# Performance work log

Hardware: AMD Instinct MI355X
Metric: run time of the kernel (lower is better)

Reference implementation:

```python
"""Hybrid chunk-causal streaming-encoder trunk.

DEPTH layers, each one pre-RMSNorm mixer sub-layer with a residual add. The
normalised input goes through ONE combined input projection whose columns are
partitioned among three parallel branches:
  A) forgetting attention (FoX): softmax attention with a data-dependent
     cumulative log-forget-gate bias, per-frame causal, no rotary;
  B) Mamba-2 SSD: grouped B/C, causal depthwise conv on x|B|C, chunked scan,
     D skip, gated grouped RMSNorm with SiLU(z);
  C) differential attention: (softmax1 - lambda * softmax2) V with learned
     lambda, per-head RMSNorm, partial rotary (first quarter of head dims),
     block-causal chunk mask.
A and C carry their own SiLU gate path (Mamba-block widening); B uses its z.
Each branch is projected to D_MODEL, the three are merged by per-channel
sigmoid gates computed from the normalised input, then one output projection.
A final RMSNorm follows the last layer.

Input  x: (BATCH, SEQ, D_MODEL) float32
Output  : (BATCH, SEQ, D_MODEL)
"""
import math
import jax
import jax.numpy as jnp
from jax import lax
import numpy as np

D_MODEL = 1024
BATCH = 16
SEQ = 2048
DEPTH = 2

CHUNK = 64
Q_BLOCK = 128
N_BRANCH = 3
BRANCH_W = D_MODEL
EPS = 1e-6

FOX_HD = 64
FOX_HEADS = BRANCH_W // FOX_HD

SSM_HD = 64
SSM_HEADS = BRANCH_W // SSM_HD
SSM_W = SSM_HEADS * SSM_HD
SSM_GROUPS = 4
SSM_STATE = 128
SSM_CONV_K = 4
SSM_CONV_DIM = SSM_W + 2 * SSM_GROUPS * SSM_STATE

DIFF_HD = 64
DIFF_HEADS = BRANCH_W // (2 * DIFF_HD)
DIFF_QK_W = DIFF_HEADS * 2 * DIFF_HD
DIFF_V_W = DIFF_HEADS * 2 * DIFF_HD
ROPE_THETA = 500000.0
ROT_DIM = DIFF_HD // 4

SPLIT_SIZES = (
    BRANCH_W, BRANCH_W, BRANCH_W, FOX_HEADS, BRANCH_W,
    SSM_W, SSM_CONV_DIM, SSM_HEADS,
    DIFF_QK_W, DIFF_QK_W, DIFF_V_W, DIFF_V_W,
    N_BRANCH * D_MODEL,
)
N_IN = sum(SPLIT_SIZES)


def rmsnorm(x, w):
    x32 = x.astype(jnp.float32)
    y = x32 * lax.rsqrt(jnp.mean(x32 * x32, axis=-1, keepdims=True) + EPS)
    return (y * w.astype(jnp.float32)).astype(x.dtype)


def partial_rope(x, cos, sin):
    half = ROT_DIM // 2
    x1 = x[..., :half]
    x2 = x[..., half:ROT_DIM]
    rest = x[..., ROT_DIM:]
    rot = jnp.concatenate([x1 * cos - x2 * sin, x2 * cos + x1 * sin], axis=-1)
    return jnp.concatenate([rot.astype(x.dtype), rest], axis=-1)


def causal_depthwise_conv(u, w, b):
    y = lax.conv_general_dilated(
        u, w[:, None, :].astype(u.dtype), window_strides=(1,),
        padding=[(SSM_CONV_K - 1, 0)], dimension_numbers=('NWC', 'WIO', 'NWC'),
        feature_group_count=u.shape[-1])
    return y + b


def forgetting_attention(q, k, v, log_f):
    L = q.shape[2]
    F = jnp.cumsum(log_f, axis=-1)
    scale = q.shape[-1] ** -0.5
    outs = []
    for i in range(L // Q_BLOCK):
        q0, q1 = i * Q_BLOCK, (i + 1) * Q_BLOCK
        s = jnp.einsum('bhqd,bhkd->bhqk', q[:, :, q0:q1], k[:, :, :q1]).astype(jnp.float32) * scale
        s = s + F[:, :, q0:q1, None] - F[:, :, None, :q1]
        tq = jnp.arange(q0, q1)[:, None]
        tk = jnp.arange(q1)[None, :]
        s = jnp.where(tk <= tq, s, -jnp.inf)
        p = jax.nn.softmax(s, axis=-1).astype(v.dtype)
        outs.append(jnp.einsum('bhqk,bhkd->bhqd', p, v[:, :, :q1]))
    return jnp.concatenate(outs, axis=2)


def differential_attention(q, k, v, lam):
    L = q.shape[3]
    scale = q.shape[-1] ** -0.5
    outs = []
    for i in range(L // Q_BLOCK):
        q0, q1 = i * Q_BLOCK, (i + 1) * Q_BLOCK
        s = jnp.einsum('bhcqd,bhckd->bhcqk', q[:, :, :, q0:q1], k[:, :, :, :q1]).astype(jnp.float32) * scale
        cq = (jnp.arange(q0, q1) // CHUNK)[:, None]
        ck = (jnp.arange(q1) // CHUNK)[None, :]
        s = jnp.where(ck <= cq, s, -jnp.inf)
        p = jax.nn.softmax(s, axis=-1)
        a = (p[:, :, 0] - lam * p[:, :, 1]).astype(v.dtype)
        outs.append(jnp.einsum('bhqk,bhkd->bhqd', a, v[:, :, :q1]))
    return jnp.concatenate(outs, axis=2)


def ssd_scan(x, dt, a, b, c):
    bsz, L, H, P = x.shape
    G, N = b.shape[-2], b.shape[-1]
    nc = L // CHUNK
    hg = H // G
    x = x.reshape(bsz, nc, CHUNK, G, hg, P)
    dt = dt.reshape(bsz, nc, CHUNK, G, hg)
    b = b.reshape(bsz, nc, CHUNK, G, N)
    c = c.reshape(bsz, nc, CHUNK, G, N)
    xdt = x * dt[..., None].astype(x.dtype)
    a_cs = jnp.cumsum(dt * a.reshape(G, hg), axis=2)
    seg = a_cs[:, :, :, None] - a_cs[:, :, None, :]
    tril = jnp.tril(jnp.ones((CHUNK, CHUNK), dtype=bool))[:, :, None, None]
    decay = jnp.exp(jnp.where(tril, seg, -jnp.inf))
    cb = jnp.einsum('bclgn,bcsgn->bclsg', c, b)
    y_diag = jnp.einsum('bclsg,bclsgh,bcsghp->bclghp', cb, decay, xdt)
    decay_states = jnp.exp(a_cs[:, :, -1:] - a_cs)
    states = jnp.einsum('bcsgn,bcsgh,bcsghp->bcghpn', b, decay_states, xdt)
    chunk_decay = jnp.exp(a_cs[:, :, -1])

    def step(h, inp):
        st, dec = inp
        h_new = h * dec[..., None, None] + st
        return h_new, h

    init = jnp.zeros((bsz, G, hg, P, N), dtype=states.dtype)
    _, prev = lax.scan(step, init, (states.swapaxes(0, 1), chunk_decay.swapaxes(0, 1)))
    prev = prev.swapaxes(0, 1)
    y_off = jnp.einsum('bclgn,bcghpn,bclgh->bclghp', c, prev, jnp.exp(a_cs))
    return (y_diag + y_off).reshape(bsz, L, H, P)


def hybrid_layer(x, layer, norm_w, w_in, b_forget, conv_w, conv_b, dt_bias, a_log,
                 d_skip, ssm_norm_w, diff_lambda, subln_w, w_branch, w_out, cos, sin):
    bsz, L, _ = x.shape
    h = rmsnorm(x, norm_w)
    proj = jnp.einsum('bld,de->ble', h, w_in)
    split_points = np.cumsum(SPLIT_SIZES)[:-1].tolist()
    (fq, fk, fv, ff, fg, sz, sxbc, sdt, dq, dk, dv, dg, mg) = jnp.split(proj, split_points, axis=-1)

    def heads(t, n, d):
        return t.reshape(bsz, L, n, d).transpose(0, 2, 1, 3)
    log_f = jax.nn.log_sigmoid((ff + b_forget).astype(jnp.float32)).transpose(0, 2, 1)
    o_a = forgetting_attention(heads(fq, FOX_HEADS, FOX_HD), heads(fk, FOX_HEADS, FOX_HD),
                               heads(fv, FOX_HEADS, FOX_HD), log_f)
    y_a = o_a.transpose(0, 2, 1, 3).reshape(bsz, L, BRANCH_W) * jax.nn.silu(fg)

    xbc = jax.nn.silu(causal_depthwise_conv(sxbc, conv_w, conv_b))
    gn = SSM_GROUPS * SSM_STATE
    xs, bs, cs = jnp.split(xbc, [SSM_W, SSM_W + gn], axis=-1)
    dt = jax.nn.softplus((sdt + dt_bias).astype(jnp.float32))
    a = -jnp.exp(a_log.astype(jnp.float32))
    xh = xs.reshape(bsz, L, SSM_HEADS, SSM_HD)
    y = ssd_scan(xh, dt, a, bs.reshape(bsz, L, SSM_GROUPS, SSM_STATE),
                 cs.reshape(bsz, L, SSM_GROUPS, SSM_STATE))
    y = (y + xh * d_skip[:, None]).reshape(bsz, L, SSM_W)
    yg = (y * jax.nn.silu(sz)).reshape(bsz, L, SSM_GROUPS, SSM_W // SSM_GROUPS)
    y_b = rmsnorm(yg, jnp.ones((SSM_W // SSM_GROUPS,), jnp.float32)).reshape(bsz, L, SSM_W) * ssm_norm_w

    q = partial_rope(dq.reshape(bsz, L, DIFF_HEADS, 2, DIFF_HD), cos, sin).transpose(0, 2, 3, 1, 4)
    k = partial_rope(dk.reshape(bsz, L, DIFF_HEADS, 2, DIFF_HD), cos, sin).transpose(0, 2, 3, 1, 4)
    v = heads(dv, DIFF_HEADS, 2 * DIFF_HD)
    lam_init = 0.8 - 0.6 * math.exp(-0.3 * layer)
    lp = diff_lambda.astype(jnp.float32)
    lam = jnp.exp(jnp.sum(lp[0] * lp[1])) - jnp.exp(jnp.sum(lp[2] * lp[3])) + lam_init
    o_c = differential_attention(q, k, v, lam)
    o_c = rmsnorm(o_c, subln_w) * (1.0 - lam_init)
    y_c = o_c.transpose(0, 2, 1, 3).reshape(bsz, L, DIFF_V_W) * jax.nn.silu(dg)

    gates = jax.nn.sigmoid(mg).reshape(bsz, L, N_BRANCH, D_MODEL)
    branches = jnp.stack([y_a, y_b, y_c], axis=2)
    proj_br = jnp.einsum('blnw,nwd->blnd', branches, w_branch)
    merged = jnp.sum(gates * proj_br, axis=2)
    return x + jnp.einsum('bld,de->ble', merged, w_out)


def setup_inputs(seed: int = 0) -> dict:
    key = jax.random.key(seed)
    ks = jax.random.split(key, 16)
    f32 = jnp.float32
    x = jax.random.normal(ks[0], (BATCH, SEQ, D_MODEL), f32)
    norm_w = 1.0 + 0.02 * jax.random.normal(ks[1], (DEPTH, D_MODEL), f32)
    w_in = jax.random.normal(ks[2], (DEPTH, D_MODEL, N_IN), f32) * D_MODEL ** -0.5
    b_forget = jax.random.uniform(ks[3], (DEPTH, FOX_HEADS), f32, minval=1.0, maxval=4.0)
    conv_w = jax.random.normal(ks[4], (DEPTH, SSM_CONV_K, SSM_CONV_DIM), f32) * SSM_CONV_K ** -0.5
    conv_b = 0.01 * jax.random.normal(ks[5], (DEPTH, SSM_CONV_DIM), f32)
    dt0 = jnp.exp(jax.random.uniform(ks[6], (DEPTH, SSM_HEADS), f32,
                                     minval=math.log(1e-3), maxval=math.log(1e-1)))
    dt_bias = dt0 + jnp.log(-jnp.expm1(-dt0))
    a_log = jnp.log(jax.random.uniform(ks[7], (DEPTH, SSM_HEADS), f32, minval=1.0, maxval=16.0))
    d_skip = 1.0 + 0.02 * jax.random.normal(ks[8], (DEPTH, SSM_HEADS), f32)
    ssm_norm_w = 1.0 + 0.02 * jax.random.normal(ks[9], (DEPTH, SSM_W), f32)
    diff_lambda = 0.1 * jax.random.normal(ks[10], (DEPTH, 4, DIFF_HD), f32)
    subln_w = 1.0 + 0.02 * jax.random.normal(ks[11], (DEPTH, 2 * DIFF_HD), f32)
    w_branch = jax.random.normal(ks[12], (DEPTH, N_BRANCH, BRANCH_W, D_MODEL), f32) * BRANCH_W ** -0.5
    w_out = jax.random.normal(ks[13], (DEPTH, D_MODEL, D_MODEL), f32) * D_MODEL ** -0.5
    final_norm_w = 1.0 + 0.02 * jax.random.normal(ks[14], (D_MODEL,), f32)
    return {'x': x, 'norm_w': norm_w, 'w_in': w_in, 'b_forget': b_forget, 'conv_w': conv_w,
            'conv_b': conv_b, 'dt_bias': dt_bias, 'a_log': a_log, 'd_skip': d_skip,
            'ssm_norm_w': ssm_norm_w, 'diff_lambda': diff_lambda, 'subln_w': subln_w,
            'w_branch': w_branch, 'w_out': w_out, 'final_norm_w': final_norm_w}


def reference(x, norm_w, w_in, b_forget, conv_w, conv_b, dt_bias, a_log, d_skip,
              ssm_norm_w, diff_lambda, subln_w, w_branch, w_out, final_norm_w):
    L = x.shape[1]
    pos = jnp.arange(L, dtype=jnp.float32)
    inv_freq = ROPE_THETA ** (-jnp.arange(0, ROT_DIM, 2, dtype=jnp.float32) / ROT_DIM)
    ang = pos[:, None] * inv_freq[None, :]
    cos = jnp.cos(ang)[:, None, None, :]
    sin = jnp.sin(ang)[:, None, None, :]
    for layer in range(DEPTH):
        x = hybrid_layer(x, layer, norm_w[layer], w_in[layer], b_forget[layer], conv_w[layer],
                         conv_b[layer], dt_bias[layer], a_log[layer], d_skip[layer],
                         ssm_norm_w[layer], diff_lambda[layer], subln_w[layer],
                         w_branch[layer], w_out[layer], cos, sin)
    return rmsnorm(x, final_norm_w)
```

## Files before the change

### kernel.hip

```cpp
#include <hip/hip_runtime.h>
#include <hip/hip_cooperative_groups.h>
#include <cstdio>
#include <cstdint>
#include <cstddef>
#include <cmath>
namespace cg = cooperative_groups;
namespace pg8 {
#define PG8_LAS __attribute__((address_space(3)))
typedef unsigned short bf16_t;
typedef short bf16x8 __attribute__((ext_vector_type(8)));
typedef float f32x4 __attribute__((ext_vector_type(4)));
typedef unsigned u32x4 __attribute__((ext_vector_type(4)));
constexpr int BM = 256, BK = 64, HALF = 128, HTB = HALF * BK * 2  , STAGE_BYTES = 8 * HTB, NXCD = 8, WGM = 8;

__host__ __device__ __forceinline__ int lds_byte(int r, int c) { const int st = (r >> 4) * 2 + (c >> 5), rr = r & 15, cc = c & 31, ob = rr * 64 + cc * 2; return st * 1024 + (ob ^ (((ob >> 9) & 1) << 5)); }
__host__ __device__ __forceinline__ void stage_rc(int b, int& R, int& C) { const int st = b / 1024, sb = b % 1024, swz = sb ^ (((sb >> 9) & 1) << 5); R = (st >> 1) * 16 + swz / 64; C = (st & 1) * 32 + (swz % 64) / 2; }
__host__ __device__ __forceinline__ int perm32(int rho) { const int n = rho >> 4, i = rho & 15; return 8 * (i >> 2) + 4 * n + (i & 3); }

struct Unit { int pm, pn; };
struct Gemm { const bf16_t* A; const bf16_t* Bt; int M, N, K, lda; };

struct StaticOrder {
    int nM, nN, nwg, G, c;
    __host__ __device__ void init(int M, int N, int G_, int c_) { nM = M / BM; nN = N / BM; nwg = nM * nN; G = G_; c = c_; }
// ... 149 lines not shown
        for (int t = 0; t < nt; t += 2) {
            const bool last = (t == nt - 2);
            const char* a1 = cA + (size_t)(t + 1) * kstep;
            const char* a2 = last ? nA : cA + (size_t)(t + 2) * kstep; const char* b2 = last ? nB : cB + (size_t)(t + 2) * kstep;
            const char* a3 = a2 + kstep; const char* b3 = b2 + kstep;
            if (last && has_next) S.a_ready(nxt);
            if constexpr (SP2) {
            PG8_LDB(B0, 0, 0); PG8_LDB(B1, 0, 1); PG8_SCHED; PG8_LDA(At, 0, 0); PG8_STAGE(PG8_SA(1, 1), a1 + hstepA, voffA);
            PG8_WAIT_V(8); PG8_WAIT_L(0); PG8_BAR; PG8_MMA(0, 0, At, B0); PG8_MMA(0, 1, At, B1); PG8_BAR; PG8_SCHED;
            PG8_LDA(At, 0, 1); PG8_STAGE(PG8_SB(0, 0), b2, voffB); PG8_STAGE(PG8_SB(0, 1), b2 + hstepB, voffB); PG8_STAGE(PG8_SA(0, 0), a2, voffA);
            PG8_WAIT_V(8); PG8_WAIT_L(0); PG8_BAR; PG8_MMA(1, 0, At, B0); PG8_MMA(1, 1, At, B1); PG8_BAR; PG8_SCHED;
            PG8_LDB(B0, 1, 0); PG8_LDB(B1, 1, 1); PG8_SCHED; PG8_LDA(At, 1, 0); PG8_STAGE(PG8_SA(0, 1), a2 + hstepA, voffA);
            PG8_WAIT_V(8); PG8_WAIT_L(0); PG8_BAR; PG8_MMA(0, 0, At, B0); PG8_MMA(0, 1, At, B1); PG8_BAR; PG8_SCHED;
            PG8_LDA(At, 1, 1); PG8_STAGE(PG8_SB(1, 0), b3, voffB); PG8_STAGE(PG8_SB(1, 1), b3 + hstepB, voffB); PG8_STAGE(PG8_SA(1, 0), a3, voffA);
            PG8_WAIT_V(8); PG8_WAIT_L(0); PG8_BAR; PG8_MMA(1, 0, At, B0); PG8_MMA(1, 1, At, B1); PG8_BAR; PG8_SCHED;
            } else {
            PG8_LDB(B0, 0, 0); PG8_SCHED; PG8_LDA(At, 0, 0); PG8_STAGE(PG8_SA(1, 1), a1 + hstepA, voffA);
            PG8_WAIT_L(8); PG8_BAR; PG8_WAIT_L(0); PG8_MMA(0, 0, At, B0); PG8_BAR; PG8_SCHED;
            PG8_LDB(B1, 0, 1); PG8_STAGE(PG8_SB(0, 0), b2, voffB);
            PG8_BAR; PG8_WAIT_L(0); PG8_MMA(0, 1, At, B1); PG8_BAR;
            PG8_LDA(At, 0, 1); PG8_STAGE(PG8_SA(0, 0), a2, voffA);
            PG8_BAR; PG8_WAIT_L(0); PG8_MMA(1, 0, At, B0); PG8_BAR; PG8_SCHED;
            PG8_STAGE(PG8_SB(0, 1), b2 + hstepB, voffB);
            PG8_WAIT_V(6); PG8_BAR; PG8_MMA(1, 1, At, B1); PG8_BAR;
            PG8_LDB(B0, 1, 0); PG8_SCHED; PG8_LDA(At, 1, 0); PG8_STAGE(PG8_SA(0, 1), a2 + hstepA, voffA);
            PG8_WAIT_L(8); PG8_BAR; PG8_WAIT_L(0); PG8_MMA(0, 0, At, B0); PG8_BAR; PG8_SCHED;
            PG8_LDB(B1, 1, 1); PG8_STAGE(PG8_SB(1, 0), b3, voffB);
            PG8_BAR; PG8_WAIT_L(0); PG8_MMA(0, 1, At, B1); PG8_BAR;
            PG8_LDA(At, 1, 1); PG8_STAGE(PG8_SA(1, 0), a3, voffA);
            PG8_BAR; PG8_WAIT_L(0); PG8_MMA(1, 0, At, B0); PG8_BAR; PG8_SCHED;
            PG8_STAGE(PG8_SB(1, 1), b3 + hstepB, voffB);
            PG8_WAIT_V(6); PG8_BAR; PG8_MMA(1, 1, At, B1); PG8_BAR;
            }
        }
        if constexpr (ALIGN_EPI) { if (wr == 0) PG8_BAR; }
        if constexpr (!Epi::AFTER_DRAIN) { E(acc, cur, wr, wc, fr, fq); S.done(cur); }
        if (!has_next) break;
#pragma unroll
        for (int a = 0; a < 2; ++a)
#pragma unroll
            for (int b = 0; b < 2; ++b)
#pragma unroll
                for (int m = 0; m < 4; ++m)
#pragma unroll
                    for (int n = 0; n < 2; ++n) acc[a][b][m][n] = (f32x4){0.f, 0.f, 0.f, 0.f};
        cur = nxt; cA = nA; cB = nB; ++ui;
        if constexpr (ALIGN_EPI) { if (wr == 1) PG8_BAR; }
    }
    PG8_WAIT_V(0);
    if constexpr (!ALIGN_EPI) { if (wr == 0) PG8_BAR; }
    PG8_BAR;
    if constexpr (Epi::AFTER_DRAIN) { E.fused(acc, cur, wr, wc, fr, fq, lds, wid, lane); S.done(cur); }
#undef PG8_SA
#undef PG8_SB
#undef PG8_STAGE
#undef PG8_LDA
#undef PG8_LDB
#undef PG8_MMA
#undef PG8_WAIT_V
#undef PG8_WAIT_L
#undef PG8_BAR
#undef PG8_SCHED
}
}

#define LAS __attribute__((address_space(3)))
typedef unsigned short bf16_t;
typedef short bf16x8 __attribute__((ext_vector_type(8)));
typedef short v4i16_t __attribute__((ext_vector_type(4)));
typedef float f32x4 __attribute__((ext_vector_type(4)));
typedef float f32x16 __attribute__((ext_vector_type(16)));
typedef unsigned u32x4 __attribute__((ext_vector_type(4)));
typedef unsigned u32x2 __attribute__((ext_vector_type(2)));
typedef float f32x2 __attribute__((ext_vector_type(2)));

constexpr int DM = 1024, SEQ = 2048, NBATCH = 16, MT = NBATCH * SEQ;
constexpr int GB = 4, TG = GB * SEQ, NGRP = NBATCH / GB;
constexpr int LDP = pg8::LDP, NP = 14592, NIN = 14368;
constexpr int C_FQ = 0, C_FK = 1024, C_FV = 2048, C_FG = 3072, C_SZ = 4096, C_XBC = 5120, C_DQ = 7168, C_DK = 8192, C_DV = 9216, C_DG = 10240, C_MG = 11264;
constexpr float EPS = 1e-6f, LOG2E = 1.4426950408889634f, C2 = 0.125f * 1.4426950408889634f;
constexpr int NTHR = 512, NWAVES = 8;
constexpr int LDS_BYTES = 147456, LDS_MISC = 131072 + 8192;

constexpr size_t WS_CTR = 0, WS_ROPE = 65536, WS_LAM = WS_ROPE + 131072, WS_WIN = 1u << 20;
constexpr size_t WS_WBR = WS_WIN + (size_t)2 * NP * 1024 * 2;
constexpr size_t WS_WOUT = WS_WBR + (size_t)6 * 1024 * 1024 * 2;
constexpr size_t WS_H = WS_WOUT + (size_t)2 * 1024 * 1024 * 2;
constexpr size_t WS_PROJ = WS_H + (size_t)MT * 1024 * 2;
constexpr size_t WS_SMALL = WS_PROJ + (size_t)TG * LDP * 2;
constexpr size_t WS_F2 = WS_SMALL + (size_t)TG * 32 * 4;
constexpr size_t WS_CD = WS_F2 + (size_t)GB * 16 * SEQ * 4;
constexpr size_t WS_M32 = WS_CD + 65536;
constexpr size_t WS_M16 = WS_M32 + (size_t)TG * 1024 * 4;
constexpr size_t WS_ST = WS_M16 + (size_t)TG * 1024 * 2;
constexpr size_t WS_END = WS_ST + (size_t)GB * 32 * 16 * 8192 * 4;

struct Args { const float* in[15]; float* out; unsigned char* ws; };

__device__ __forceinline__ unsigned f2bf(float f) { unsigned u = __builtin_bit_cast(unsigned, f); return (u + 0x7fffu + ((u >> 16) & 1u)) >> 16; }
__device__ __forceinline__ unsigned pk2(float lo, float hi) { return pg8::cvt_pk_bf16(lo, hi); }
__device__ __forceinline__ float bflo(unsigned w) { return __uint_as_float(w << 16); }
__device__ __forceinline__ float bfhi(unsigned w) { return __uint_as_float(w & 0xffff0000u); }
__device__ __forceinline__ float bf1(bf16_t b) { return __uint_as_float(((unsigned)b) << 16); }
__device__ __forceinline__ float wave_sum(float v) {
#pragma unroll
    for (int o = 1; o < 64; o <<= 1) v += __shfl_xor(v, o);
    return v;
}
__device__ __forceinline__ int crow(int r, int hi) { return (r & 3) + 8 * (r >> 2) + 4 * hi; }
#define LDS_WAIT() asm volatile("s_waitcnt lgkmcnt(0)" ::: "memory")
#define THREAD_IDS() int tid = threadIdx.x; asm volatile("" : "+v"(tid)); const int lane = tid & 63; const int wave = __builtin_amdgcn_readfirstlane(tid >> 6); (void)lane; (void)wave
#define MFMA32(a, b, c) __builtin_amdgcn_mfma_f32_32x32x16_bf16((a), (b), (c), 0, 0, 0)
#define MFMA16(a, b, c) __builtin_amdgcn_mfma_f32_16x16x32_bf16((a), (b), (c), 0, 0, 0)

__device__ __forceinline__ int next_unit(unsigned* ctr, unsigned char* lds) {
    volatile int* slot = (volatile int*)(lds + LDS_MISC);
    __syncthreads();
    if (threadIdx.x == 0) *slot = (int)atomicAdd(ctr, 1u);
    __syncthreads();
    return *slot;
}

__device__ __forceinline__ int win_src_col(int n) {
    if (n < 3072) return n;
    if (n < 7168) return n + 16;
    if (n < 14336) return n + 32;
    if (n < 14352) return 3072 + (n - 14336);
    if (n < 14368) return 7184 + (n - 14352);
    return -1;
}
template <bool MAP> __device__ __forceinline__ void transpose_item(const float* W, int K, int Nsrc, bf16_t* WT, float* scr, int kb, int nb, int lane) {
    const int k0 = 64 * kb, n0 = 32 * nb;
    const int nn = n0 + (lane & 31); const int src = MAP ? win_src_col(nn) : nn;
#pragma unroll 8
    for (int i = 0; i < 32; ++i) { const int kk = 2 * i + (lane >> 5); scr[kk * 33 + (lane & 31)] = (src >= 0) ? W[(size_t)(k0 + kk) * Nsrc + src] : 0.f; }
    LDS_WAIT();
    const int c = lane & 7;
#pragma unroll
    for (int j = 0; j < 4; ++j) { const int n = (lane >> 3) + 8 * j; const float* s = scr + (8 * c) * 33 + n;
        u32x4 o; o.x = pk2(s[0 * 33], s[1 * 33]); o.y = pk2(s[2 * 33], s[3 * 33]); o.z = pk2(s[4 * 33], s[5 * 33]); o.w = pk2(s[6 * 33], s[7 * 33]);
        *(u32x4*)(WT + (size_t)(n0 + n) * K + k0 + 8 * c) = o; }
    LDS_WAIT();
}
__device__ __forceinline__ void p0_prologue(const Args& a, unsigned char* lds) {
    THREAD_IDS();
    unsigned char* ws = a.ws;
    float* scr = (float*)(lds + wave * 8448);
    const int gw = blockIdx.x * NWAVES + wave, NGW = gridDim.x * NWAVES;
    constexpr int I_IN = 16 * (NP / 32), I_SQ = 16 * 32;
    constexpr int NITEMS = 2 * I_IN + 8 * I_SQ;
    for (int it = gw; it < NITEMS; it += NGW) {
        int r = it;
        if (r < 2 * I_IN) { const int layer = r / I_IN; r -= layer * I_IN;
            transpose_item<true>(a.in[2] + (size_t)layer * 1024 * NIN, 1024, NIN, (bf16_t*)(ws + WS_WIN) + (size_t)layer * NP * 1024, scr, r / (NP / 32), r % (NP / 32), lane); continue; }
        r -= 2 * I_IN;
        if (r < 6 * I_SQ) { const int mi = r / I_SQ; r -= mi * I_SQ;
            transpose_item<false>(a.in[12] + (size_t)mi * 1024 * 1024, 1024, 1024, (bf16_t*)(ws + WS_WBR) + (size_t)mi * 1024 * 1024, scr, r / 32, r % 32, lane); continue; }
        r -= 6 * I_SQ;
        { const int mi = r / I_SQ; r -= mi * I_SQ;
            transpose_item<false>(a.in[13] + (size_t)mi * 1024 * 1024, 1024, 1024, (bf16_t*)(ws + WS_WOUT) + (size_t)mi * 1024 * 1024, scr, r / 32, r % 32, lane); }
    }
    for (int idx = blockIdx.x * NTHR + tid; idx < SEQ * 8; idx += gridDim.x * NTHR) {
        const int pos = idx >> 3, i = idx & 7;
        const float inv = powf(500000.0f, -(float)(2 * i) / 16.0f);
        const float ang = (float)pos * inv;
        ((f32x2*)(ws + WS_ROPE))[idx] = (f32x2){cosf(ang), sinf(ang)};
    }
// ... 333 lines not shown
                for (int r = 0; r < 16; ++r) o[i][r] *= alpha;
            bf16x8 pf[4];
            { u32x4 w;
              w.x = pk2(p0[0], p0[1]); w.y = pk2(p0[2], p0[3]); w.z = pk2(p0[4], p0[5]); w.w = pk2(p0[6], p0[7]); pf[0] = __builtin_bit_cast(bf16x8, w);
              w.x = pk2(p0[8], p0[9]); w.y = pk2(p0[10], p0[11]); w.z = pk2(p0[12], p0[13]); w.w = pk2(p0[14], p0[15]); pf[1] = __builtin_bit_cast(bf16x8, w);
              w.x = pk2(p1[0], p1[1]); w.y = pk2(p1[2], p1[3]); w.z = pk2(p1[4], p1[5]); w.w = pk2(p1[6], p1[7]); pf[2] = __builtin_bit_cast(bf16x8, w);
              w.x = pk2(p1[8], p1[9]); w.y = pk2(p1[10], p1[11]); w.z = pk2(p1[12], p1[13]); w.w = pk2(p1[14], p1[15]); pf[3] = __builtin_bit_cast(bf16x8, w); }
            const unsigned char* vb = lds + OFF_V + (4 * hi + ((lane & 15) >> 2)) * VP + (16 * ((lane >> 4) & 1) + 4 * (lane & 3)) * 2;
#pragma unroll
            for (int ks = 0; ks < 4; ++ks)
#pragma unroll
                for (int dvt = 0; dvt < DV / 32; ++dvt) {
                    const v4i16_t lo = vtr(vb + 16 * ks * VP + dvt * 64), h8 = vtr(vb + (16 * ks + 8) * VP + dvt * 64);
                    const bf16x8 vf = (bf16x8){lo[0], lo[1], lo[2], lo[3], h8[0], h8[1], h8[2], h8[3]};
                    o[dvt] = MFMA32(vf, pf[ks], o[dvt]);
                    if (DV == 128) __builtin_amdgcn_sched_barrier(0);
                }
        }
        __syncthreads();
        if (t + 1 < NT) ATT_STORE();
        __syncthreads();
    }
#undef ATT_LOAD
#undef ATT_STORE
    l_out = l + __shfl_xor(l, 32);
}

__device__ __forceinline__ void fox_unit(const Args& a, int bh, int qb, unsigned char* lds, bool dry = false) {
    THREAD_IDS(); const int wid = wave;
    const int bl = bh >> 4, h = bh & 15, q0 = qb * 256, r32 = lane & 31, hi = lane >> 5;
    bf16_t* PROJ = (bf16_t*)(a.ws + WS_PROJ);
    const size_t rowb = (size_t)bl * SEQ;
    f32x16 o[2]; float l;
    attn_pass<64, true>(o, l, PROJ + (rowb + q0 + 32 * wid) * LDP + C_FQ + h * 64, PROJ + rowb * LDP + C_FK + h * 64, PROJ + rowb * LDP + C_FV + h * 64,
                        (const float*)(a.ws + WS_F2) + (size_t)bh * SEQ, q0, lds);
    const float inv = 1.0f / l;
    bf16_t* orow = PROJ + (rowb + q0 + 32 * wid + r32) * LDP;
    bf16_t* owr = dry ? (bf16_t*)(a.ws + WS_M16) + (rowb + q0 + 32 * wid + r32) * 1024 : orow + C_FQ;
#pragma unroll
    for (int dvt = 0; dvt < 2; ++dvt)
#pragma unroll
        for (int g4 = 0; g4 < 4; ++g4) { const int dv = 32 * dvt + 8 * g4 + 4 * hi;
            const u32x2 gw = *(const u32x2*)(orow + C_FG + h * 64 + dv);
            u32x2 w; w.x = pk2(o[dvt][4 * g4] * inv * bflo(gw.x), o[dvt][4 * g4 + 1] * inv * bfhi(gw.x)); w.y = pk2(o[dvt][4 * g4 + 2] * inv * bflo(gw.y), o[dvt][4 * g4 + 3] * inv * bfhi(gw.y));
            *(u32x2*)(owr + h * 64 + dv) = w; }
}
__device__ __forceinline__ void diff_unit(const Args& a, int layer, int bh, int qb, unsigned char* lds, bool dry = false) {
    THREAD_IDS(); const int wid = wave;
    const int bl = bh >> 3, h = bh & 7, q0 = qb * 256, r32 = lane & 31, hi = lane >> 5;
    bf16_t* PROJ = (bf16_t*)(a.ws + WS_PROJ);
    const size_t rowb = (size_t)bl * SEQ;
    const float lam = ((const float*)(a.ws + WS_LAM))[layer * 2], lami = ((const float*)(a.ws + WS_LAM))[layer * 2 + 1];
    f32x16 o1[4]; float l1, l2;
    float* scr = (float*)(a.ws + WS_M32) + ((size_t)((bh * 8 + qb) * 8 + wid) * 64 + lane) * 64;
    attn_pass<128, false>(o1, l1, PROJ + (rowb + q0 + 32 * wid) * LDP + C_DQ + h * 128, PROJ + rowb * LDP + C_DK + h * 128, PROJ + rowb * LDP + C_DV + h * 128, nullptr, q0, lds);
    { const float inv = 1.0f / l1;
#pragma unroll
      for (int i = 0; i < 4; ++i)
#pragma unroll
          for (int r = 0; r < 16; r += 4) *(f32x4*)(scr + i * 16 + r) = (f32x4){o1[i][r] * inv, o1[i][r + 1] * inv, o1[i][r + 2] * inv, o1[i][r + 3] * inv}; }
    attn_pass<128, false>(o1, l2, PROJ + (rowb + q0 + 32 * wid) * LDP + C_DQ + h * 128 + 64, PROJ + rowb * LDP + C_DK + h * 128 + 64, PROJ + rowb * LDP + C_DV + h * 128, nullptr, q0, lds);
    const float sc2 = lam / l2; float ss = 0.f;
#pragma unroll
    for (int i = 0; i < 4; ++i)
#pragma unroll
        for (int r = 0; r < 16; r += 4) { const f32x4 c1 = *(const f32x4*)(scr + i * 16 + r);
#pragma unroll
            for (int k = 0; k < 4; ++k) { const float v = c1[k] - sc2 * o1[i][r + k]; o1[i][r + k] = v; ss += v * v; } }
    ss += __shfl_xor(ss, 32);
    const float rs = rsqrtf(ss * (1.0f / 128.0f) + EPS) * (1.0f - lami);
    bf16_t* orow = PROJ + (rowb + q0 + 32 * wid + r32) * LDP;
    const float* sw = a.in[11] + layer * 128;
    bf16_t* owr = dry ? (bf16_t*)(a.ws + WS_M16) + (rowb + q0 + 32 * wid + r32) * 1024 : orow + C_DQ;
#pragma unroll
    for (int dvt = 0; dvt < 4; ++dvt)
#pragma unroll
        for (int g4 = 0; g4 < 4; ++g4) { const int dv = 32 * dvt + 8 * g4 + 4 * hi;
            const u32x2 gw = *(const u32x2*)(orow + C_DG + h * 128 + dv); const f32x4 wv = *(const f32x4*)(sw + dv);
            u32x2 w; w.x = pk2(o1[dvt][4 * g4] * rs * wv.x * bflo(gw.x), o1[dvt][4 * g4 + 1] * rs * wv.y * bfhi(gw.x));
            w.y = pk2(o1[dvt][4 * g4 + 2] * rs * wv.z * bflo(gw.y), o1[dvt][4 * g4 + 3] * rs * wv.w * bfhi(gw.y));
            *(u32x2*)(owr + h * 128 + dv) = w; }
}

__global__ void __launch_bounds__(NTHR, 2) hybrid_fwd(Args args) {
    extern __shared__ __attribute__((aligned(16))) unsigned char lds[];
    cg::grid_group grid = cg::this_grid();
    unsigned char* ws = args.ws;
    unsigned* CTR = (unsigned*)(ws + WS_CTR);
    LAS unsigned char* ldsl = (LAS unsigned char*)lds;

#ifndef PHM
#define PHM 0xffff
#endif
    if (PHM & 1) p0_prologue(args, lds);
    grid.sync();
    for (int layer = 0; layer < 2; ++layer) {
        const float* xin = (layer == 0) ? args.in[0] : args.out;
        if (PHM & 2) norm_rows<true>(xin, args.in[1] + layer * 1024, (bf16_t*)(ws + WS_H), nullptr);
        grid.sync();
        for (int g = 0; g < NGRP; ++g) {
            const int pass = layer * NGRP + g;
            if (PHM & 4) { pg8::Gemm gm{(const bf16_t*)(ws + WS_H) + (size_t)g * TG * 1024, (const bf16_t*)(ws + WS_WIN) + (size_t)layer * NP * 1024, TG, NP, 1024, 1024};
              pg8::StaticOrder S; S.init(TG, NP, (int)gridDim.x, (int)blockIdx.x);
              pg8::EpiProj E{(bf16_t*)(ws + WS_PROJ), (float*)(ws + WS_SMALL), args.in[3] + layer * 16, args.in[6] + layer * 16};
              pg8::gemm_phase<pg8::EpiProj, pg8::StaticOrder, true, true>(ldsl, gm, S, E); }
            if (g > 0 && blockIdx.x >= 128) {
              pg8::Gemm gm{(const bf16_t*)(ws + WS_M16), (const bf16_t*)(ws + WS_WOUT) + (size_t)layer * 1024 * 1024, TG, 1024, 1024, 1024};
              pg8::StaticOrder S; S.init(TG, 1024, (int)gridDim.x, (int)blockIdx.x - 128);
              pg8::EpiRes E{xin + (size_t)(g - 1) * TG * 1024, args.out + (size_t)(g - 1) * TG * 1024};
              pg8::gemm_phase<pg8::EpiRes, pg8::StaticOrder, true, true>(ldsl, gm, S, E); }
            grid.sync();
#ifndef EXPER
#define EXPER 0
#endif
            if (EXPER == 2) { pg8::Gemm gm{(const bf16_t*)(ws + WS_H) + (size_t)g * TG * 1024, (const bf16_t*)(ws + WS_WIN) + (size_t)layer * NP * 1024, TG, NP, 1024, 1024};
              pg8::StaticOrder S; S.init(TG, NP, (int)gridDim.x, (int)blockIdx.x);
              pg8::EpiProj E{(bf16_t*)(ws + WS_PROJ), (float*)(ws + WS_SMALL), args.in[3] + layer * 16, args.in[6] + layer * 16};
              pg8::gemm_phase<pg8::EpiProj, pg8::StaticOrder, true, true>(ldsl, gm, S, E); grid.sync(); }
            if (EXPER == 3) { unsigned* ctr = CTR + (24 + pass) * 64;
              for (;;) { const int u = next_unit(ctr, lds); if (u >= 512) break; ssd_states_unit(args, layer, u, lds); } grid.sync(); }
            { unsigned* ctr = CTR + (pass * 3 + 0) * 64;
              for (;;) { const int u = next_unit(ctr, lds); if (u >= 648) break;
                  if (u < 512) { if (PHM & 8) ssd_states_unit(args, layer, u, lds); }
                  else if (u < 640) { if (PHM & 16) rope_unit(args, u - 512); }
                  else if (PHM & 32) fcum_unit(args, u - 640); } }
            grid.sync();
            if (EXPER == 1) { unsigned* ctr = CTR + (24 + pass) * 64;
              for (;;) { const int u = next_unit(ctr, lds); if (u >= 768) break;
                  if (u < 256) diff_unit(args, layer, u & 31, 7 - (u >> 5), lds, true);
                  else { const int j = u - 256; fox_unit(args, j & 63, 7 - (j >> 6), lds, true); } } grid.sync(); }
            { unsigned* ctr = CTR + (pass * 3 + 1) * 64;
              for (;;) { const int u = next_unit(ctr, lds); if (u >= 1024) break;
                  if (u < 256) ssd_scan_unit(args, u);
                  else if (u < 512) { const int j = u - 256; diff_unit(args, layer, j & 31, 7 - (j >> 5), lds); }
                  else { const int j = u - 512; fox_unit(args, j & 63, 7 - (j >> 6), lds); } } }
            grid.sync();
            if (EXPER == 3) { unsigned* ctr = CTR + (32 + pass) * 64;
              for (;;) { const int u = next_unit(ctr, lds); if (u >= 512) break; ssd_out_unit(args, layer, u, lds, true); } grid.sync(); }
            { const int n = (blockIdx.x < 128) ? 0 : 2;
              const int ycol = (n == 0) ? C_FQ : C_DQ;
              pg8::Gemm gm{(const bf16_t*)(ws + WS_PROJ) + ycol, (const bf16_t*)(ws + WS_WBR) + (size_t)(layer * 3 + n) * 1024 * 1024, TG, 1024, 1024, LDP};
              pg8::StaticOrder S; S.init(TG, 1024, (int)gridDim.x, (int)(blockIdx.x & 127));
              pg8::EpiGate E{(const bf16_t*)(ws + WS_PROJ) + C_MG + n * 1024, (float*)(ws + WS_M32), (bf16_t*)(ws + WS_M16), n};
              pg8::gemm_phase<pg8::EpiGate, pg8::StaticOrder, true, true>(ldsl, gm, S, E); }
            { unsigned* ctr = CTR + (pass * 3 + 2) * 64;
              for (;;) { const int u = next_unit(ctr, lds); if (u >= 512) break; ssd_out_unit(args, layer, u, lds); } }
            grid.sync();
            { pg8::Gemm gm{(const bf16_t*)(ws + WS_PROJ) + C_SZ, (const bf16_t*)(ws + WS_WBR) + (size_t)(layer * 3 + 1) * 1024 * 1024, TG, 1024, 1024, LDP};
              pg8::StaticOrder S; S.init(TG, 1024, (int)gridDim.x, (int)blockIdx.x);
              pg8::EpiGate E{(const bf16_t*)(ws + WS_PROJ) + C_MG + 1024, (float*)(ws + WS_M32), (bf16_t*)(ws + WS_M16), 1};
              pg8::gemm_phase<pg8::EpiGate, pg8::StaticOrder, true, true>(ldsl, gm, S, E); }
            grid.sync();
        }
        { pg8::Gemm gm{(const bf16_t*)(ws + WS_M16), (const bf16_t*)(ws + WS_WOUT) + (size_t)layer * 1024 * 1024, TG, 1024, 1024, 1024};
          pg8::StaticOrder S; S.init(TG, 1024, (int)gridDim.x, (int)blockIdx.x);
          pg8::EpiRes E{xin + (size_t)(NGRP - 1) * TG * 1024, args.out + (size_t)(NGRP - 1) * TG * 1024};
          pg8::gemm_phase<pg8::EpiRes, pg8::StaticOrder, true, true>(ldsl, gm, S, E); }
        grid.sync();
    }
    if (PHM & 4096) norm_rows<false>(args.out, args.in[14], nullptr, args.out);
}

extern "C" void kernel_launch(void* const* d_in, const int* in_sizes, int n_in, void* d_out, int out_size, void* d_ws, size_t ws_size, hipStream_t stream) {
    static int grid = 0;
    if (grid == 0) {
        if (n_in != 15 || out_size != MT * DM || ws_size < WS_END) { fprintf(stderr, "kernel_launch: unexpected shapes (n_in %d out %d ws %zu need %zu)\n", n_in, out_size, ws_size, (size_t)WS_END); grid = -1; return; }
        int dev = 0, cus = 0, per_cu = 0;
        hipGetDevice(&dev); hipDeviceGetAttribute(&cus, hipDeviceAttributeMultiprocessorCount, dev);
        if (hipFuncSetAttribute((const void*)hybrid_fwd, hipFuncAttributeMaxDynamicSharedMemorySize, LDS_BYTES) != hipSuccess) { fprintf(stderr, "kernel_launch: hipFuncSetAttribute failed\n"); grid = -1; return; }
        if (hipOccupancyMaxActiveBlocksPerMultiprocessor(&per_cu, (const void*)hybrid_fwd, NTHR, LDS_BYTES) != hipSuccess || per_cu < 1) { fprintf(stderr, "kernel_launch: occupancy query gave %d\n", per_cu); per_cu = 1; }
        (void)hipGetLastError();
        grid = cus * 1;
    }
    if (grid < 0) return;
    Args a{};
    for (int i = 0; i < 15; ++i) a.in[i] = (const float*)d_in[i];
    a.out = (float*)d_out; a.ws = (unsigned char*)d_ws;
    void* kargs[] = {&a};
    hipError_t e = hipLaunchCooperativeKernel((const void*)hybrid_fwd, dim3(grid), dim3(NTHR), kargs, LDS_BYTES, stream);
    if (e != hipSuccess) fprintf(stderr, "kernel_launch: cooperative launch failed: %s (grid %d)\n", hipGetErrorString(e), grid);
}
```

Measured before the change: 7.291 ms.

## Replace cooperative grid.sync with hierarchical per-XCD atomic barrier

Swaps the cooperative-groups grid barrier for a custom two-level barrier. Blocks first arrive on a per-XCD counter, and only the last arriver in each XCD touches a global counter, which is meant to cut cross-die atomic traffic and barrier latency across roughly 25 syncs. It also reorders the dynamic work units so the small fcum and rope units are dispatched before the SSD state units, and drops the PHM gating on those units. The cost is hand-written barrier code with spin timeouts, relaxed atomics and explicit fences, which risks subtle memory-ordering bugs.

```diff
diff --git a/kernel.hip b/kernel.hip
--- a/kernel.hip
+++ b/kernel.hip
@@ -255,7 +255,7 @@
 constexpr int NTHR = 512, NWAVES = 8;
 constexpr int LDS_BYTES = 147456, LDS_MISC = 131072 + 8192;
 
-constexpr size_t WS_CTR = 0, WS_ROPE = 65536, WS_LAM = WS_ROPE + 131072, WS_WIN = 1u << 20;
+constexpr size_t WS_CTR = 0, WS_BAR = 32768, WS_ROPE = 65536, WS_LAM = WS_ROPE + 131072, WS_WIN = 1u << 20;
 constexpr size_t WS_WBR = WS_WIN + (size_t)2 * NP * 1024 * 2;
 constexpr size_t WS_WOUT = WS_WBR + (size_t)6 * 1024 * 1024 * 2;
 constexpr size_t WS_H = WS_WOUT + (size_t)2 * 1024 * 1024 * 2;
@@ -755,6 +755,74 @@
             *(u32x2*)(owr + h * 128 + dv) = w; }
 }
 
+#define XB_TMO      128
+#define XB_XCNT(j)  (256  + 64 * (j))
+#define XB_XSUB(j)  (1280 + 64 * (j))
+#define XB_XGEN(j)  (2304 + 64 * (j))
+#define XB_TOP      3328
+#define XB_TOPGEN   3392
+#define XCD_BAR_WORDS 3456
+#define XB_SPIN_CAP (1u << 18)
+
+__device__ __forceinline__ unsigned xb_ld(unsigned* p)              { return __hip_atomic_load(p, __ATOMIC_RELAXED, __HIP_MEMORY_SCOPE_AGENT); }
+__device__ __forceinline__ unsigned xb_add(unsigned* p, unsigned v) { return __hip_atomic_fetch_add(p, v, __ATOMIC_RELAXED, __HIP_MEMORY_SCOPE_AGENT); }
+__device__ __forceinline__ unsigned xb_xcc_id() { return (unsigned)__builtin_amdgcn_s_getreg((3 << 11) | 20) & 0xFu; }
+#define XB_SPIN(cond, bar) do { unsigned _sp = 0; while (cond) { __builtin_amdgcn_s_sleep(1); \
+    if ((++_sp & 255u) == 0u) { if (xb_ld(&(bar)[XB_TMO])) break; if (_sp > XB_SPIN_CAP) { atomicAdd(&(bar)[XB_TMO], 1u); break; } } } } while (0)
+
+struct XcdBarrier {
+    unsigned* bar; unsigned x;
+    volatile LAS unsigned* st;
+};
+
+__device__ __forceinline__ XcdBarrier xcd_barrier_post(unsigned* bar, volatile LAS unsigned* st) {
+    XcdBarrier b; b.bar = bar; b.x = xb_xcc_id(); b.st = st;
+    if (threadIdx.x == 0) (void)xb_add(&bar[XB_XCNT(b.x)], 1u);
+    return b;
+}
+__device__ __forceinline__ void xcd_barrier_complete(unsigned* bar, unsigned x, unsigned& nloc, unsigned& nx) {
+    const unsigned G = gridDim.x * gridDim.y * gridDim.z;
+    unsigned sum, cnt, mine, sp = 0u;
+    for (;;) {
+        sum = 0u; cnt = 0u; mine = 0u;
+#pragma unroll
+        for (unsigned j = 0; j < 16; ++j) { const unsigned c = xb_ld(&bar[XB_XCNT(j)]); sum += c; cnt += (c > 0u) ? 1u : 0u; mine = (j == x) ? c : mine; }
+        if (sum == G) break;
+        __builtin_amdgcn_s_sleep(1);
+        if ((++sp & 255u) == 0u) { if (xb_ld(&bar[XB_TMO])) break; if (sp > XB_SPIN_CAP) { atomicAdd(&bar[XB_TMO], 1u); break; } }
+    }
+    nloc = mine > 0u ? mine : 1u; nx = cnt > 0u ? cnt : 1u;
+}
+
+__device__ __forceinline__ void xcd_barrier(const XcdBarrier& b) {
+    asm volatile("s_waitcnt vmcnt(0)" ::: "memory");
+    __syncthreads();
+    if (threadIdx.x == 0) {
+        unsigned* bar = b.bar;
+        __builtin_amdgcn_s_waitcnt(0);
+        unsigned nloc = b.st[0], nx = b.st[1];
+        if (nloc == 0u) { xcd_barrier_complete(bar, b.x, nloc, nx); b.st[0] = nloc; b.st[1] = nx; }
+        const unsigned old = xb_add(&bar[XB_XSUB(b.x)], 1u);
+        const unsigned gen = old / nloc;
+        if (old + 1u == (gen + 1u) * nloc) {
+            __builtin_amdgcn_fence(__ATOMIC_RELEASE, "agent");
+            asm volatile("s_waitcnt vmcnt(0)" ::: "memory");
+            const unsigned og = xb_add(&bar[XB_TOP], 1u);
+            const unsigned tg = og / nx;
+            if (og + 1u == (tg + 1u) * nx) xb_add(&bar[XB_TOPGEN], 1u);
+            else XB_SPIN(xb_ld(&bar[XB_TOPGEN]) == tg, bar);
+            __builtin_amdgcn_fence(__ATOMIC_ACQUIRE, "agent");
+            xb_add(&bar[XB_XGEN(b.x)], 1u);
+            asm volatile("s_waitcnt vmcnt(0)" ::: "memory");
+        } else {
+            XB_SPIN(xb_ld(&bar[XB_XGEN(b.x)]) == gen, bar);
+            __builtin_amdgcn_fence(__ATOMIC_ACQUIRE, "agent");
+            asm volatile("s_waitcnt vmcnt(0)" ::: "memory");
+        }
+    }
+    __syncthreads();
+}
+
 __global__ void __launch_bounds__(NTHR, 2) hybrid_fwd(Args args) {
     extern __shared__ __attribute__((aligned(16))) unsigned char lds[];
     cg::grid_group grid = cg::this_grid();
@@ -765,12 +833,17 @@
 #ifndef PHM
 #define PHM 0xffff
 #endif
-    if (PHM & 1) p0_prologue(args, lds);
+    { volatile LAS unsigned* st0 = (volatile LAS unsigned*)(ldsl + LDS_MISC + 64); if (threadIdx.x < 2) st0[threadIdx.x] = 0u; }
+    if (blockIdx.x == 0) { unsigned* bw = (unsigned*)(ws + WS_BAR); for (int i = threadIdx.x; i < XCD_BAR_WORDS; i += NTHR) bw[i] = 0u; }
+    __syncthreads();
+    p0_prologue(args, lds);
     grid.sync();
+    const XcdBarrier xbar = xcd_barrier_post((unsigned*)(ws + WS_BAR), (volatile LAS unsigned*)(ldsl + LDS_MISC + 64));
+#define GRID_SYNC() xcd_barrier(xbar)
     for (int layer = 0; layer < 2; ++layer) {
         const float* xin = (layer == 0) ? args.in[0] : args.out;
         if (PHM & 2) norm_rows<true>(xin, args.in[1] + layer * 1024, (bf16_t*)(ws + WS_H), nullptr);
-        grid.sync();
+        GRID_SYNC();
         for (int g = 0; g < NGRP; ++g) {
             const int pass = layer * NGRP + g;
             if (PHM & 4) { pg8::Gemm gm{(const bf16_t*)(ws + WS_H) + (size_t)g * TG * 1024, (const bf16_t*)(ws + WS_WIN) + (size_t)layer * NP * 1024, TG, NP, 1024, 1024};
@@ -782,34 +855,35 @@
               pg8::StaticOrder S; S.init(TG, 1024, (int)gridDim.x, (int)blockIdx.x - 128);
               pg8::EpiRes E{xin + (size_t)(g - 1) * TG * 1024, args.out + (size_t)(g - 1) * TG * 1024};
               pg8::gemm_phase<pg8::EpiRes, pg8::StaticOrder, true, true>(ldsl, gm, S, E); }
-            grid.sync();
+            GRID_SYNC();
 #ifndef EXPER
 #define EXPER 0
 #endif
             if (EXPER == 2) { pg8::Gemm gm{(const bf16_t*)(ws + WS_H) + (size_t)g * TG * 1024, (const bf16_t*)(ws + WS_WIN) + (size_t)layer * NP * 1024, TG, NP, 1024, 1024};
               pg8::StaticOrder S; S.init(TG, NP, (int)gridDim.x, (int)blockIdx.x);
               pg8::EpiProj E{(bf16_t*)(ws + WS_PROJ), (float*)(ws + WS_SMALL), args.in[3] + layer * 16, args.in[6] + layer * 16};
-              pg8::gemm_phase<pg8::EpiProj, pg8::StaticOrder, true, true>(ldsl, gm, S, E); grid.sync(); }
+              pg8::gemm_phase<pg8::EpiProj, pg8::StaticOrder, true, true>(ldsl, gm, S, E); GRID_SYNC(); }
             if (EXPER == 3) { unsigned* ctr = CTR + (24 + pass) * 64;
-              for (;;) { const int u = next_unit(ctr, lds); if (u >= 512) break; ssd_states_unit(args, layer, u, lds); } grid.sync(); }
+              for (;;) { const int u = next_unit(ctr, lds); if (u >= 512) break; ssd_states_unit(args, layer, u, lds); } GRID_SYNC(); }
+            if (EXPER == 5) { for (int q = 0; q < 10; ++q) GRID_SYNC(); }
             { unsigned* ctr = CTR + (pass * 3 + 0) * 64;
               for (;;) { const int u = next_unit(ctr, lds); if (u >= 648) break;
-                  if (u < 512) { if (PHM & 8) ssd_states_unit(args, layer, u, lds); }
-                  else if (u < 640) { if (PHM & 16) rope_unit(args, u - 512); }
-                  else if (PHM & 32) fcum_unit(args, u - 640); } }
-            grid.sync();
+                  if (u < 8) fcum_unit(args, u);
+                  else if (u < 136) rope_unit(args, u - 8);
+                  else ssd_states_unit(args, layer, u - 136, lds); } }
+            GRID_SYNC();
             if (EXPER == 1) { unsigned* ctr = CTR + (24 + pass) * 64;
               for (;;) { const int u = next_unit(ctr, lds); if (u >= 768) break;
                   if (u < 256) diff_unit(args, layer, u & 31, 7 - (u >> 5), lds, true);
-                  else { const int j = u - 256; fox_unit(args, j & 63, 7 - (j >> 6), lds, true); } } grid.sync(); }
+                  else { const int j = u - 256; fox_unit(args, j & 63, 7 - (j >> 6), lds, true); } } GRID_SYNC(); }
             { unsigned* ctr = CTR + (pass * 3 + 1) * 64;
               for (;;) { const int u = next_unit(ctr, lds); if (u >= 1024) break;
                   if (u < 256) ssd_scan_unit(args, u);
                   else if (u < 512) { const int j = u - 256; diff_unit(args, layer, j & 31, 7 - (j >> 5), lds); }
                   else { const int j = u - 512; fox_unit(args, j & 63, 7 - (j >> 6), lds); } } }
-            grid.sync();
+            GRID_SYNC();
             if (EXPER == 3) { unsigned* ctr = CTR + (32 + pass) * 64;
-              for (;;) { const int u = next_unit(ctr, lds); if (u >= 512) break; ssd_out_unit(args, layer, u, lds, true); } grid.sync(); }
+              for (;;) { const int u = next_unit(ctr, lds); if (u >= 512) break; ssd_out_unit(args, layer, u, lds, true); } GRID_SYNC(); }
             { const int n = (blockIdx.x < 128) ? 0 : 2;
               const int ycol = (n == 0) ? C_FQ : C_DQ;
               pg8::Gemm gm{(const bf16_t*)(ws + WS_PROJ) + ycol, (const bf16_t*)(ws + WS_WBR) + (size_t)(layer * 3 + n) * 1024 * 1024, TG, 1024, 1024, LDP};
@@ -818,18 +892,18 @@
               pg8::gemm_phase<pg8::EpiGate, pg8::StaticOrder, true, true>(ldsl, gm, S, E); }
             { unsigned* ctr = CTR + (pass * 3 + 2) * 64;
               for (;;) { const int u = next_unit(ctr, lds); if (u >= 512) break; ssd_out_unit(args, layer, u, lds); } }
-            grid.sync();
+            GRID_SYNC();
             { pg8::Gemm gm{(const bf16_t*)(ws + WS_PROJ) + C_SZ, (const bf16_t*)(ws + WS_WBR) + (size_t)(layer * 3 + 1) * 1024 * 1024, TG, 1024, 1024, LDP};
               pg8::StaticOrder S; S.init(TG, 1024, (int)gridDim.x, (int)blockIdx.x);
               pg8::EpiGate E{(const bf16_t*)(ws + WS_PROJ) + C_MG + 1024, (float*)(ws + WS_M32), (bf16_t*)(ws + WS_M16), 1};
               pg8::gemm_phase<pg8::EpiGate, pg8::StaticOrder, true, true>(ldsl, gm, S, E); }
-            grid.sync();
+            GRID_SYNC();
         }
         { pg8::Gemm gm{(const bf16_t*)(ws + WS_M16), (const bf16_t*)(ws + WS_WOUT) + (size_t)layer * 1024 * 1024, TG, 1024, 1024, 1024};
           pg8::StaticOrder S; S.init(TG, 1024, (int)gridDim.x, (int)blockIdx.x);
           pg8::EpiRes E{xin + (size_t)(NGRP - 1) * TG * 1024, args.out + (size_t)(NGRP - 1) * TG * 1024};
           pg8::gemm_phase<pg8::EpiRes, pg8::StaticOrder, true, true>(ldsl, gm, S, E); }
-        grid.sync();
+        GRID_SYNC();
     }
     if (PHM & 4096) norm_rows<false>(args.out, args.in[14], nullptr, args.out);
 }
```

Result: faster. 6.460 ms (-11.4%).
